# Performance work log

Hardware: AMD Instinct MI355X
Metric: run time of the kernel (lower is better)

Reference implementation:

```python
"""One inference step of a 2-layer hybrid decoder trunk (YOCO-style dual path).

Layer pattern (DEPTH layers, N_A = DEPTH // 2 pooling layers, then N_B = DEPTH - N_A MLA layers):
  A layer : h += pool_scale * GroupLinear(causal multi-scale mean pool(u) - u),  u = RMSNorm(h)
  B layer : h += MLA(RMSNorm(h)) attending to ONE shared compressed latent + rotary key,
            computed once from the stream after the last A layer (incl. its MLP and PLE add)
  every layer then: h += W2 relu(W1 RMSNorm(h))^2 ;  h += sigmoid(RMSNorm(h) Wg) * (p[i] Wp)
  final RMSNorm.

Inputs:
  x_prompt (BATCH, SEQ, D_MODEL), x_sample (DEC_BATCH, DEC_SEQ, D_MODEL)
  p_prompt (DEPTH, BATCH, SEQ, PLE_DIM), p_sample (DEPTH, DEC_BATCH, DEC_SEQ, PLE_DIM)
  state_pool (N_A, DEC_BATCH, POOL_BUF, D_MODEL): last POOL_BUF normalised pooling inputs
  cache_latent (N_POOL_PAGES, PAGE_SIZE, KV_RANK), cache_krope (N_POOL_PAGES, PAGE_SIZE, QK_ROPE): paged
  page_table (DEC_BATCH, PAST_LEN // PAGE_SIZE) int32, then the weights.

Returns the tuple
  (y_prompt (BATCH, SEQ, D_MODEL),
   y_sample (DEC_BATCH, DEC_SEQ, D_MODEL),
   pool_prompt (N_A, BATCH, POOL_BUF, D_MODEL),
   pool_sample (N_A, DEC_BATCH, POOL_BUF, D_MODEL),
   latent_prompt (BATCH, SEQ, KV_RANK), krope_prompt (BATCH, SEQ, QK_ROPE),
   latent_sample (DEC_BATCH, DEC_SEQ, KV_RANK), krope_sample (DEC_BATCH, DEC_SEQ, QK_ROPE))
"""
import math
import jax, jax.numpy as jnp
from jax import lax

D_MODEL = 1024
BATCH = 2
SEQ = 8192
DEPTH = 2
DEC_BATCH = 128
DEC_SEQ = 8
PAST_LEN = 8192
PAGE_SIZE = 128

N_A = DEPTH // 2
N_B = DEPTH - N_A
POOL_WINDOWS = (2, 4, 8, 16)
POOL_GROUPS = 4
POOL_GC = D_MODEL // POOL_GROUPS
POOL_BUF = max(POOL_WINDOWS) - 1
N_HEADS = D_MODEL // 128
Q_RANK = 3 * D_MODEL // 8
KV_RANK = D_MODEL // 4
QK_NOPE = 128
QK_ROPE = 64
V_DIM = 128
SM_SCALE = 1.0 / math.sqrt(QK_NOPE + QK_ROPE)
ROPE_THETA = 10000.0
D_FF = 4 * D_MODEL
PLE_DIM = 256
Q_BLOCK = 128
NORM_EPS = 1e-6
NEG_INF = -1e30


def _rmsnorm(x, g):
    xf = x.astype(jnp.float32)
    y = xf * lax.rsqrt(jnp.mean(xf * xf, axis=-1, keepdims=True) + NORM_EPS)
    return (y * g.astype(jnp.float32)).astype(x.dtype)


def _rope(x, pos):
    half = x.shape[-1] // 2
    inv_freq = jnp.power(ROPE_THETA, -jnp.arange(half, dtype=jnp.float32) / half)
    ang = pos.astype(jnp.float32)[:, None] * inv_freq[None, :]
    cos = jnp.cos(ang)[:, None, :]
    sin = jnp.sin(ang)[:, None, :]
    xf = x.astype(jnp.float32)
    x1, x2 = xf[..., :half], xf[..., half:]
    return jnp.concatenate([x1 * cos - x2 * sin, x2 * cos + x1 * sin], axis=-1).astype(x.dtype)


def _pool_mixer(u, buf, start_pos, w_grp, scale):
    T = u.shape[1]
    u_ext = jnp.concatenate([buf.astype(u.dtype), u], axis=1)
    cs = jnp.cumsum(u_ext.astype(jnp.float32), axis=1)
    cs = jnp.concatenate([jnp.zeros_like(cs[:, :1]), cs], axis=1)
    end = cs[:, POOL_BUF + 1:POOL_BUF + 1 + T]
    pos = start_pos + jnp.arange(T)
    uf = u.astype(jnp.float32)
    diffs = []
    for g, w in enumerate(POOL_WINDOWS):
        sl = slice(g * POOL_GC, (g + 1) * POOL_GC)
        win = end[..., sl] - cs[:, POOL_BUF + 1 - w:POOL_BUF + 1 - w + T, sl]
        cnt = jnp.minimum(pos + 1, w).astype(jnp.float32)[None, :, None]
        diffs.append(win / cnt - uf[..., sl])
    d = jnp.stack(diffs, axis=2).astype(u.dtype)
    mixed = jnp.einsum('btgc,gcd->btgd', d, w_grp).reshape(u.shape)
    return mixed * scale, u_ext[:, -POOL_BUF:]


def _shared_kv(h, pos, norm_kv, w_dkv, kv_norm):
    ckr = _rmsnorm(h, norm_kv) @ w_dkv
    c = _rmsnorm(ckr[..., :KV_RANK], kv_norm)
    kr = _rope(ckr[..., KV_RANK:][:, :, None, :], pos)[:, :, 0, :]
    return c, kr


def _mla_queries(u, pos, w_dq, q_norm, w_uq, w_uk):
    cq = _rmsnorm(u @ w_dq, q_norm)
    q = jnp.einsum('btr,rhe->bthe', cq, w_uq)
    q_lat = jnp.einsum('bthn,rhn->bthr', q[..., :QK_NOPE], w_uk)
    return q_lat, _rope(q[..., QK_NOPE:], pos)


def _latent_attend(q_lat, q_rope, parts):
    scores = []
    for c, kr, mask in parts:
        s = (jnp.einsum('bqhr,bkr->bhqk', q_lat, c)
             + jnp.einsum('bqhe,bke->bhqk', q_rope, kr)).astype(jnp.float32) * SM_SCALE
        if mask is not None:
            s = jnp.where(mask, s, NEG_INF)
        scores.append(s)
    probs = jax.nn.softmax(jnp.concatenate(scores, axis=-1), axis=-1)
    outs = []
    off = 0
    for c, _, _ in parts:
        n = c.shape[1]
        outs.append(jnp.einsum('bhqk,bkr->bqhr', probs[..., off:off + n].astype(c.dtype), c))
        off += n
    return sum(outs[1:], outs[0])


def _prompt_attention(q_lat, q_rope, c, kr):
    b, S = q_lat.shape[:2]
    nb = S // Q_BLOCK
    k_pos = jnp.arange(S)

    def blk(args):
        ql, qr, qpos = args
        mask = k_pos[None, :] <= qpos[:, None]
        return _latent_attend(ql, qr, [(c, kr, mask)])

    def split(a):
        return jnp.moveaxis(a.reshape((b, nb, Q_BLOCK) + a.shape[2:]), 1, 0)

    out = lax.map(blk, (split(q_lat), split(q_rope), k_pos.reshape(nb, Q_BLOCK)))
    return jnp.moveaxis(out, 0, 1).reshape((b, S) + out.shape[3:])


def _trunk(x, p, pool_state, past_c, past_kr, start_pos, w):
    T = x.shape[1]
    pos = start_pos + jnp.arange(T)
    h = x
    new_pool = []
    c = kr = None
    for i in range(DEPTH):
        u = _rmsnorm(h, w['norm_mix'][i])
        if i < N_A:
            mix, buf = _pool_mixer(u, pool_state[i], start_pos, w['pool_w'][i], w['pool_scale'][i])
            new_pool.append(buf)
        else:
            j = i - N_A
            q_lat, q_rope = _mla_queries(u, pos, w['w_dq'][j], w['q_norm'][j], w['w_uq'][j], w['w_uk'])
            if past_c is None:
                att = _prompt_attention(q_lat, q_rope, c, kr)
            else:
                causal = jnp.arange(T)[None, :] <= jnp.arange(T)[:, None]
                att = _latent_attend(q_lat, q_rope, [(past_c, past_kr, None), (c, kr, causal)])
            o = jnp.einsum('bqhr,rhv->bqhv', att, w['w_uv'])
            mix = jnp.einsum('bqhv,hvd->bqd', o, w['w_o'][j])
        h = h + mix
        a = jax.nn.relu(_rmsnorm(h, w['norm_mlp'][i]) @ w['w_up'][i])
        h = h + (a * a) @ w['w_down'][i]
        gate = jax.nn.sigmoid(_rmsnorm(h, w['norm_ple'][i]) @ w['w_ple_gate'][i])
        h = h + gate * (p[i] @ w['w_ple_proj'][i])
        if i == N_A - 1:
            c, kr = _shared_kv(h, pos, w['norm_kv'], w['w_dkv'], w['kv_norm'])
    return _rmsnorm(h, w['norm_final']), jnp.stack(new_pool), c, kr


def setup_inputs(seed: int = 0) -> dict:
    key = jax.random.key(seed)
    ks = iter(jax.random.split(key, 40))
    f32 = jnp.float32

    def nrm(shape, scale=1.0):
        return jax.random.normal(next(ks), shape, f32) * scale

    def gain(shape):
        return 1.0 + 0.1 * nrm(shape)

    n_pages = PAST_LEN // PAGE_SIZE
    n_pool = (DEC_BATCH * n_pages * 5) // 4
    page_table = jax.random.permutation(next(ks), n_pool)[:DEC_BATCH * n_pages]
    page_table = page_table.reshape(DEC_BATCH, n_pages).astype(jnp.int32)
    return {
        'x_prompt': nrm((BATCH, SEQ, D_MODEL)),
        'x_sample': nrm((DEC_BATCH, DEC_SEQ, D_MODEL)),
        'p_prompt': nrm((DEPTH, BATCH, SEQ, PLE_DIM)),
        'p_sample': nrm((DEPTH, DEC_BATCH, DEC_SEQ, PLE_DIM)),
        'state_pool': nrm((N_A, DEC_BATCH, POOL_BUF, D_MODEL)),
        'cache_latent': nrm((n_pool, PAGE_SIZE, KV_RANK)),
        'cache_krope': nrm((n_pool, PAGE_SIZE, QK_ROPE)),
        'page_table': page_table,
        'norm_mix': gain((DEPTH, D_MODEL)),
        'norm_mlp': gain((DEPTH, D_MODEL)),
        'norm_ple': gain((DEPTH, D_MODEL)),
        'pool_w': nrm((N_A, POOL_GROUPS, POOL_GC, POOL_GC), POOL_GC ** -0.5),
        'pool_scale': gain((N_A, D_MODEL)),
        'norm_kv': gain((D_MODEL,)),
        'w_dkv': nrm((D_MODEL, KV_RANK + QK_ROPE), D_MODEL ** -0.5),
        'kv_norm': gain((KV_RANK,)),
        'w_uk': nrm((KV_RANK, N_HEADS, QK_NOPE), KV_RANK ** -0.5),
        'w_uv': nrm((KV_RANK, N_HEADS, V_DIM), KV_RANK ** -0.5),
        'w_dq': nrm((N_B, D_MODEL, Q_RANK), D_MODEL ** -0.5),
        'q_norm': gain((N_B, Q_RANK)),
        'w_uq': nrm((N_B, Q_RANK, N_HEADS, QK_NOPE + QK_ROPE), Q_RANK ** -0.5),
        'w_o': nrm((N_B, N_HEADS, V_DIM, D_MODEL), (N_HEADS * V_DIM) ** -0.5),
        'w_up': nrm((DEPTH, D_MODEL, D_FF), D_MODEL ** -0.5),
        'w_down': nrm((DEPTH, D_FF, D_MODEL), D_FF ** -0.5),
        'w_ple_gate': nrm((DEPTH, D_MODEL, D_MODEL), D_MODEL ** -0.5),
        'w_ple_proj': nrm((DEPTH, PLE_DIM, D_MODEL), PLE_DIM ** -0.5),
        'norm_final': gain((D_MODEL,)),
    }


def reference(x_prompt, x_sample, p_prompt, p_sample, state_pool, cache_latent, cache_krope, page_table,
              norm_mix, norm_mlp, norm_ple, pool_w, pool_scale, norm_kv, w_dkv, kv_norm, w_uk, w_uv,
              w_dq, q_norm, w_uq, w_o, w_up, w_down, w_ple_gate, w_ple_proj, norm_final):
    w = dict(norm_mix=norm_mix, norm_mlp=norm_mlp, norm_ple=norm_ple, pool_w=pool_w,
             pool_scale=pool_scale, norm_kv=norm_kv, w_dkv=w_dkv, kv_norm=kv_norm, w_uk=w_uk,
             w_uv=w_uv, w_dq=w_dq, q_norm=q_norm, w_uq=w_uq, w_o=w_o, w_up=w_up, w_down=w_down,
             w_ple_gate=w_ple_gate, w_ple_proj=w_ple_proj, norm_final=norm_final)
    zero_pool = jnp.zeros((N_A, x_prompt.shape[0], POOL_BUF, D_MODEL), x_prompt.dtype)
    y_prompt, pool_prompt, latent_prompt, krope_prompt = _trunk(
        x_prompt, p_prompt, zero_pool, None, None, 0, w)
    b = page_table.shape[0]
    n_past = page_table.shape[1] * PAGE_SIZE
    past_c = cache_latent[page_table].reshape(b, n_past, KV_RANK)
    past_kr = cache_krope[page_table].reshape(b, n_past, QK_ROPE)
    y_sample, pool_sample, latent_sample, krope_sample = _trunk(
        x_sample, p_sample, state_pool, past_c, past_kr, PAST_LEN, w)
    return (y_prompt, y_sample, pool_prompt, pool_sample, latent_prompt, krope_prompt, latent_sample, krope_sample)
```

## Files before the change

kernel.hip:

```cpp
#include <hip/hip_runtime.h>
#include <cstdio>
#include <cstdint>

#ifndef MK_N_LAUNCHES
#define MK_N_LAUNCHES 1
#endif

#define GAS __attribute__((address_space(1)))
#define LAS __attribute__((address_space(3)))
typedef unsigned short bf16_t;
typedef short bf16x8 __attribute__((ext_vector_type(8)));
typedef float f32x4 __attribute__((ext_vector_type(4)));
typedef float f32x16 __attribute__((ext_vector_type(16)));
typedef unsigned u32x2 __attribute__((ext_vector_type(2)));
typedef unsigned u32x4 __attribute__((ext_vector_type(4)));

constexpr int D = 1024, FF = 4096, PLE = 256, SEQ = 8192, NBATCH = 2, DB = 128, DS = 8;
constexpr int MP = NBATCH * SEQ;
constexpr int MS = DB * DS;
constexpr int M = MP + MS;
constexpr int KVR = 256, ROPE = 64, QR = 384, NH = 8, NOPE = 128, VD = 128, QH = NOPE + ROPE;
constexpr int NDKVQ = 768;
constexpr int PAST = 8192, PAGE = 128, NPG = PAST / PAGE;
constexpr float EPS = 1e-6f;
// ... 550 lines not shown
                *(u32x2*)(qd + i0) = w1; *(u32x2*)(qd + 32 + i0) = w2; } }
    }
};

template <bool QPERM = false>
__device__ __forceinline__ void transpose_item(const float* W, const float* kscale, int K, int N, bf16_t* WT, int row_off, LAS float* scr, int item, int lane) {
    const int nblk = N / 32, kb = item / nblk, nb = item % nblk, k0 = 64 * kb, n0 = 32 * nb;
    { f32x4 v[8];
#pragma unroll
      for (int i = 0; i < 8; ++i) v[i] = *(const f32x4*)(W + (size_t)(k0 + (lane >> 3) + 8 * i) * N + n0 + (lane & 7) * 4);
#pragma unroll
      for (int i = 0; i < 8; ++i) { const int kk = (lane >> 3) + 8 * i; f32x4 x = v[i]; if (kscale) x = x * kscale[k0 + kk];
          LAS float* d = scr + kk * 33 + (lane & 7) * 4; d[0] = x.x; d[1] = x.y; d[2] = x.z; d[3] = x.w; } }
    LDS_WAIT(); asm volatile("" ::: "memory");
    const int c = lane & 7;
#pragma unroll
    for (int j = 0; j < 4; ++j) { const int n = (lane >> 3) + 8 * j; const LAS float* s = scr + (8 * c) * 33 + n;
        u32x4 o; o.x = pk2(s[0 * 33], s[1 * 33]); o.y = pk2(s[2 * 33], s[3 * 33]); o.z = pk2(s[4 * 33], s[5 * 33]); o.w = pk2(s[6 * 33], s[7 * 33]);
        *(u32x4*)(WT + (size_t)(row_off + (QPERM ? qperm(n0 + n) : n0 + n)) * K + k0 + 8 * c) = o; }
    LDS_WAIT(); asm volatile("" ::: "memory");
}

constexpr int AK_PITCH = 400, AK_BUF = 64 * AK_PITCH;
constexpr int AV_PITCH = 136, AV_BUF = 128 * AV_PITCH;
constexpr int AV_OFF = 2 * AK_BUF, AQ_OFF = AV_OFF + 2 * AV_BUF;
static_assert(AQ_OFF + 256 * 144 <= RING_BYTES, "attention LDS");
__device__ __forceinline__ void attn_prompt_unit(const bf16_t* __restrict__ qbuf, const bf16_t* __restrict__ Kf, const bf16_t* __restrict__ Vt, bf16_t* __restrict__ obuf,
                                                 int b, int h, int qb, LAS unsigned char* lds, int tid, int wave, int lane) {
    const int r32 = lane & 31, g = lane >> 5;
    const int t_lo = qb * 256 + wave * 32, trow = t_lo + r32;
    bf16x8 qf[8];
    { const bf16_t* qp = qbuf + (size_t)(b * SEQ + trow) * (NH * QH) + h * QH + 8 * g;
      __syncthreads();
#pragma unroll
      for (int ks = 8; ks < 12; ++ks) *(LAS bf16x8*)(lds + AQ_OFF + (wave * 32 + r32) * 144 + (2 * (ks - 8) + g) * 16) = *(const bf16x8*)(qp + 16 * ks);
#pragma unroll
      for (int ks = 0; ks < 8; ++ks) qf[ks] = *(const bf16x8*)(qp + 16 * ks);
#pragma unroll
      for (int ks = 0; ks < 8; ++ks) asm volatile("" : "+v"(qf[ks])); }
    f32x16 O[4];
#pragma unroll
    for (int i = 0; i < 4; ++i)
#pragma unroll
        for (int j = 0; j < 16; ++j) O[i][j] = 0.f;
    float mrun = -1e30f, lrun = 0.f;
    const bf16_t* Kb = Kf + (size_t)(b * NH + h) * SEQ * QH;
    const bf16_t* Vb = Vt + (size_t)(b * NH + h) * VD * SEQ;
    const int NT = (qb + 1) * 4;
    int kl_off[3], vl_off[2]; size_t vg_off[2];
#pragma unroll
    for (int e = 0; e < 3; ++e) kl_off[e] = (tid >> 3) * AK_PITCH + ((tid & 7) + 8 * e) * 16;
#pragma unroll
    for (int e = 0; e < 2; ++e) { const int c = tid + 512 * e; vl_off[e] = AV_OFF + (c >> 3) * AV_PITCH + (c & 7) * 16; vg_off[e] = (size_t)(c >> 3) * SEQ + (c & 7) * 8; }
    u32x4 kst[3], vst[2];
#define AT_LOAD(j) do { _Pragma("unroll") for (int e = 0; e < 3; ++e) kst[e] = *(const u32x4*)(Kb + (size_t)(64 * (j) + (tid >> 3)) * QH + ((tid & 7) + 8 * e) * 8); \
                        _Pragma("unroll") for (int e = 0; e < 2; ++e) vst[e] = *(const u32x4*)(Vb + vg_off[e] + 64 * (j)); } while (0)
#define AT_WRITE(buf) do { _Pragma("unroll") for (int e = 0; e < 3; ++e) *(LAS u32x4*)(lds + (buf) * AK_BUF + kl_off[e]) = kst[e]; \
                           _Pragma("unroll") for (int e = 0; e < 2; ++e) { *(LAS u32x2*)(lds + (buf) * AV_BUF + vl_off[e]) = (u32x2){vst[e].x, vst[e].y}; *(LAS u32x2*)(lds + (buf) * AV_BUF + vl_off[e] + 8) = (u32x2){vst[e].z, vst[e].w}; } } while (0)
    AT_LOAD(0); AT_WRITE(0);
    __syncthreads();
    for (int j = 0; j < NT; ++j) {
        const int buf = j & 1;
        if (j + 1 < NT) AT_LOAD(j + 1);
        if (64 * j <= t_lo + 31) {
            f32x16 S0, S1;
#pragma unroll
            for (int i = 0; i < 16; ++i) { S0[i] = 0.f; S1[i] = 0.f; }
            const LAS unsigned char* kl = lds + buf * AK_BUF + r32 * AK_PITCH + g * 16;
            const LAS unsigned char* ql = lds + AQ_OFF + (wave * 32 + r32) * 144 + g * 16;
            bf16x8 ka[3][2], qr_[3];
#define AT_KLD(ks) do { ka[(ks) % 3][0] = *(const LAS bf16x8*)(kl + (ks) * 32); ka[(ks) % 3][1] = *(const LAS bf16x8*)(kl + 32 * AK_PITCH + (ks) * 32); \
                        if ((ks) >= 8) qr_[(ks) % 3] = *(const LAS bf16x8*)(ql + ((ks) - 8) * 32); } while (0)
            AT_KLD(0); AT_KLD(1);
#pragma unroll
            for (int ks = 0; ks < 12; ++ks) {
                if (ks + 2 < 12) AT_KLD(ks + 2);
                __builtin_amdgcn_sched_barrier(0);
                const bf16x8 qb_ = (ks < 8) ? qf[ks < 8 ? ks : 0] : qr_[ks % 3];
                S0 = __builtin_amdgcn_mfma_f32_32x32x16_bf16(ka[ks % 3][0], qb_, S0, 0, 0, 0);
                S1 = __builtin_amdgcn_mfma_f32_32x32x16_bf16(ka[ks % 3][1], qb_, S1, 0, 0, 0);
                __builtin_amdgcn_sched_barrier(0);
            }
#undef AT_KLD
            if (64 * j + 63 > t_lo) {
                asm volatile("" ::: "memory");
#pragma unroll
                for (int i = 0; i < 16; ++i) { const int key = 64 * j + crow(i, g); if (key > trow) S0[i] = -1e30f; if (key + 32 > trow) S1[i] = -1e30f; }
            }
            float mx = S0[0];
#pragma unroll
            for (int i = 1; i < 16; ++i) mx = fmaxf(mx, S0[i]);
#pragma unroll
            for (int i = 0; i < 16; ++i) mx = fmaxf(mx, S1[i]);
            mx = fmaxf(mx, __shfl_xor(mx, 32)) * CEXP;
            if (__any(mx > mrun + 11.5f)) {
                const float mnew = fmaxf(mrun, mx), alpha = __builtin_amdgcn_exp2f(mrun - mnew);
                mrun = mnew; lrun *= alpha;
#pragma unroll
                for (int vt = 0; vt < 4; ++vt)
#pragma unroll
                    for (int i = 0; i < 16; ++i) O[vt][i] *= alpha;
            }
            float ps = 0.f;
#pragma unroll
            for (int i = 0; i < 16; ++i) { S0[i] = __builtin_amdgcn_exp2f(S0[i] * CEXP - mrun); S1[i] = __builtin_amdgcn_exp2f(S1[i] * CEXP - mrun); ps += S0[i] + S1[i]; }
            lrun += ps;
            bf16x8 pf[4];
            { float tmp[8];
#pragma unroll
              for (int s2 = 0; s2 < 4; ++s2) {
#pragma unroll
                for (int i = 0; i < 8; ++i) tmp[i] = (s2 < 2) ? S0[8 * (s2 & 1) + i] : S1[8 * (s2 & 1) + i];
                pf[s2] = pack8(tmp); } }
            const LAS unsigned char* vl = lds + AV_OFF + buf * AV_BUF + r32 * AV_PITCH + g * 8;
            u32x4 fa[4], fb[4];
#define AT_VLD(dst, vt) do { _Pragma("unroll") for (int s2 = 0; s2 < 4; ++s2) { const u32x2 lo_ = *(const LAS u32x2*)(vl + (vt) * 32 * AV_PITCH + s2 * 32), hi_ = *(const LAS u32x2*)(vl + (vt) * 32 * AV_PITCH + s2 * 32 + 16); dst[s2] = (u32x4){lo_.x, lo_.y, hi_.x, hi_.y}; } } while (0)
#define AT_VMM(src, vt) do { _Pragma("unroll") for (int s2 = 0; s2 < 4; ++s2) O[vt] = __builtin_amdgcn_mfma_f32_32x32x16_bf16(__builtin_bit_cast(bf16x8, src[s2]), pf[s2], O[vt], 0, 0, 0); } while (0)
            AT_VLD(fa, 0); AT_VLD(fb, 1); __builtin_amdgcn_sched_barrier(0);
            AT_VMM(fa, 0); __builtin_amdgcn_sched_barrier(0);
            AT_VLD(fa, 2); __builtin_amdgcn_sched_barrier(0);
            AT_VMM(fb, 1); __builtin_amdgcn_sched_barrier(0);
            AT_VLD(fb, 3); __builtin_amdgcn_sched_barrier(0);
            AT_VMM(fa, 2); __builtin_amdgcn_sched_barrier(0);
            AT_VMM(fb, 3);
#undef AT_VLD
#undef AT_VMM
        }
        if (j + 1 < NT) AT_WRITE(buf ^ 1);
        __syncthreads();
    }
#undef AT_LOAD
#undef AT_WRITE
    const float ltot = lrun + __shfl_xor(lrun, 32), inv = 1.0f / ltot;
    bf16_t* op = obuf + (size_t)(b * SEQ + trow) * D + h * VD + 4 * g;
#pragma unroll
    for (int vt = 0; vt < 4; ++vt)
#pragma unroll
        for (int jq = 0; jq < 4; ++jq) {
            u32x2 w; w.x = pk2(O[vt][4 * jq] * inv, O[vt][4 * jq + 1] * inv); w.y = pk2(O[vt][4 * jq + 2] * inv, O[vt][4 * jq + 3] * inv);
            *(u32x2*)(op + 32 * vt + 8 * jq) = w;
        }
}

typedef short s16x4 __attribute__((ext_vector_type(4)));
constexpr int SA_KR = 32768, SA_BUF = 32768 + 64 * 144, SA_QR = 2 * SA_BUF, SA_QI = SA_QR + 64 * 144, SA_QI_PITCH = 528, SA_OI = 69632;
static_assert(SA_OI >= 65536 + 1024 && SA_OI + 64 * SA_QI_PITCH <= MISC_OFF, "O image");
static_assert(SA_QI + 64 * SA_QI_PITCH <= MISC_OFF, "sample attention LDS");
__device__ __forceinline__ int sa_off(int row, int ch) { return 256 * row + 16 * (ch ^ (((row & 3) << 2) | ((row >> 2) & 3))); }
__device__ __forceinline__ void sattn_item(const Params& P, int b, int half, LAS unsigned char* lds, int tid, int wave, int lane) {
    unsigned char* ws = P.ws;
    const int r32 = lane & 31, g = lane >> 5;
    const bool is_cmp = wave < 4;
    const int qt = wave & 1, kb = (wave >> 1) & 1;
    f32x4 sA[20], sB[20];
    const int ptv = ((const int*)P.in[I_PT])[b * NPG + half * 32 + (lane & 31)];
    const float* clat = P.in[I_CLAT]; const float* ckr = P.in[I_CKR];
#define SA_GL(e) ((((lz_ + 256 * (e)) >> 5) * KVR) + ((lz_ + 256 * (e)) & 31) * 8)
#define SA_LL(e) (((((lz_ + 256 * (e)) & 31) >> 4) * 16384) + sa_off((lz_ + 256 * (e)) >> 5, (lz_ + 256 * (e)) & 15))
#define SA_GR(e) (((lz_ + 256 * (e)) >> 3) * ROPE + ((lz_ + 256 * (e)) & 7) * 8)
#define SA_LR(e) (SA_KR + ((lz_ + 256 * (e)) >> 3) * 144 + ((lz_ + 256 * (e)) & 7) * 16)
#define SA_LOAD(S, j) do { int lz_ = tid - 256; asm volatile("" : "+v"(lz_)); const int pg_ = __builtin_amdgcn_readlane(ptv, (j) >> 1); const size_t prow_ = (size_t)pg_ * PAGE + (((j) & 1) << 6); \
        const float* lat_ = clat + prow_ * KVR; const float* kro_ = ckr + prow_ * ROPE; \
        _Pragma("unroll") for (int e = 0; e < 8; ++e) { S[2 * e] = *(const f32x4*)(lat_ + SA_GL(e)); S[2 * e + 1] = *(const f32x4*)(lat_ + SA_GL(e) + 4); } \
        _Pragma("unroll") for (int e = 0; e < 2; ++e) { S[16 + 2 * e] = *(const f32x4*)(kro_ + SA_GR(e)); S[17 + 2 * e] = *(const f32x4*)(kro_ + SA_GR(e) + 4); } } while (0)
#define SA_WRITE(S, bufo) do { int lz_ = tid - 256; asm volatile("" : "+v"(lz_)); \
        _Pragma("unroll") for (int e = 0; e < 8; ++e) *(LAS bf16x8*)(lds + (bufo) + SA_LL(e)) = pack8v(S[2 * e], S[2 * e + 1]); \
        _Pragma("unroll") for (int e = 0; e < 2; ++e) *(LAS bf16x8*)(lds + (bufo) + SA_LR(e)) = pack8v(S[16 + 2 * e], S[17 + 2 * e]); } while (0)
    bf16x8 qf[8];

    __syncthreads();
    *(LAS u32x4*)(lds + SA_QR + (tid >> 3) * 144 + (tid & 7) * 16) = *(const u32x4*)((const bf16_t*)(ws + WS_QS) + ((size_t)b * 64 + (tid >> 3)) * 320 + KVR + (tid & 7) * 8);
    if (!is_cmp) { SA_LOAD(sA, 0); }
    {
      const bf16_t* qn = (const bf16_t*)(ws + WS_QBUF) + (size_t)(MP + b * DS + (r32 & 7)) * (NH * QH) + wave * QH + 8 * g;
      bf16x8 an[8];
#pragma unroll
      for (int ks = 0; ks < 8; ++ks) { u32x4 z = {0u, 0u, 0u, 0u}; if (r32 < DS) z = *(const u32x4*)(qn + 16 * ks); an[ks] = __builtin_bit_cast(bf16x8, z); }
      const bf16_t* wk = (const bf16_t*)(ws + WS_WUKB) + (size_t)r32 * 1024 + wave * NOPE + 8 * g;
#pragma unroll 2
      for (int nt = 0; nt < 8; ++nt) {
          f32x16 acc;
#pragma unroll
          for (int i = 0; i < 16; ++i) acc[i] = 0.f;
#pragma unroll
          for (int ks = 0; ks < 8; ++ks) acc = __builtin_amdgcn_mfma_f32_32x32x16_bf16(an[ks], *(const bf16x8*)(wk + (size_t)(32 * nt) * 1024 + 16 * ks), acc, 0, 0, 0);
#pragma unroll
          for (int i = 0; i < 4; ++i) *(LAS bf16_t*)(lds + SA_QI + ((i + 4 * g) * 8 + wave) * SA_QI_PITCH + (32 * nt + r32) * 2) = (bf16_t)f2bf(acc[i]);
      } }
    __syncthreads();
    if (is_cmp) {
#pragma unroll
        for (int ks = 0; ks < 8; ++ks) qf[ks] = *(const LAS bf16x8*)(lds + SA_QI + (32 * qt + r32) * SA_QI_PITCH + (16 * ks + 8 * g) * 2);
#pragma unroll
        for (int ks = 0; ks < 8; ++ks) asm volatile("" : "+v"(qf[ks]));
    } else { SA_LOAD(sB, 1); SA_WRITE(sA, 0); }
    __syncthreads();

#define SA_COMPUTE(j, bufo) do { \
        const LAS unsigned char* kb_ = lds + (bufo); \
        f32x16 S0; \
        _Pragma("unroll") for (int i = 0; i < 16; ++i) S0[i] = 0.f; \
        int r32v = r32; asm volatile("" : "+v"(r32v)); \
        const int x_ = ((r32v & 3) << 2) | ((r32v >> 2) & 3); \
        const int krow = 256 * (r32v + 32 * kb) + 16 * ((g ^ x_) & 1), krope = SA_KR + (r32v + 32 * kb) * 144 + g * 16; \
        const LAS unsigned char* qrl = lds + SA_QR + (32 * qt + r32v) * 144 + g * 16; const LAS unsigned char* qil = lds + SA_QI + (32 * qt + r32v) * SA_QI_PITCH + g * 16; \
        _Pragma("unroll") for (int ks = 0; ks < 20; ++ks) { \
            const int o0 = (ks < 16) ? ((ks >> 3) * 16384 + krow + 32 * ((ks & 7) ^ (x_ >> 1))) : (krope + 32 * (ks - 16)); \
            const bf16x8 a0 = *(const LAS bf16x8*)(kb_ + o0); \
            bf16x8 qb_; if (ks < 8) qb_ = qf[ks < 8 ? ks : 0]; else if (ks < 16) qb_ = *(const LAS bf16x8*)(qil + 32 * ks); else qb_ = *(const LAS bf16x8*)(qrl + 32 * (ks - 16)); \
            S0 = __builtin_amdgcn_mfma_f32_32x32x16_bf16(a0, qb_, S0, 0, 0, 0); } \
        if ((j) == 64) { const int tok = (32 * qt + r32) >> 3; asm volatile("" ::: "memory"); \
            _Pragma("unroll") for (int i = 0; i < 16; ++i) { const int key = 32 * kb + crow(i, g); if (key > tok || key >= DS) S0[i] = -1e30f; } } \
        float mx = S0[0]; \
        _Pragma("unroll") for (int i = 1; i < 16; ++i) mx = fmaxf(mx, S0[i]); \
        mx = fmaxf(mx, __shfl_xor(mx, 32)) * CEXP; \
        if (__any(mx > mrun + 11.5f)) { const float mnew = fmaxf(mrun, mx), alpha = __builtin_amdgcn_exp2f(mrun - mnew); mrun = mnew; lrun *= alpha; \
            _Pragma("unroll") for (int vt = 0; vt < 8; ++vt) _Pragma("unroll") for (int i = 0; i < 16; ++i) O[vt][i] *= alpha; } \
        float ps = 0.f; \
        _Pragma("unroll") for (int i = 0; i < 16; ++i) { S0[i] = __builtin_amdgcn_exp2f(S0[i] * CEXP - mrun); ps += S0[i]; } \
        lrun += ps; \
        bf16x8 pf[2]; \
        { float tmp[8]; \
          _Pragma("unroll") for (int s2 = 0; s2 < 2; ++s2) { \
            _Pragma("unroll") for (int i = 0; i < 8; ++i) tmp[i] = S0[8 * s2 + i]; \
            pf[s2] = pack8(tmp); } } \
        int lnv = lane; asm volatile("" : "+v"(lnv)); \
        const int li = lnv & 15, q_ = li >> 2, p_ = li & 3, vsub = (lnv >> 4) & 1, gg = lnv >> 5; \
        _Pragma("unroll") for (int vt = 0; vt < 8; ++vt) { \
            const LAS unsigned char* vb_ = kb_ + (vt >> 2) * 16384 + 8192 * kb; \
            const int c0 = 4 * (vt & 3) + 2 * vsub + (p_ >> 1); \
            const int blo = 256 * (4 * gg + q_) + 16 * (c0 ^ ((q_ << 2) | gg)) + 8 * (p_ & 1); \
            const int bhi = 256 * (4 * gg + q_ + 8) + 16 * (c0 ^ ((q_ << 2) | (gg + 2))) + 8 * (p_ & 1); \
            _Pragma("unroll") for (int s2 = 0; s2 < 2; ++s2) { \
                const s16x4 lo = __builtin_amdgcn_ds_read_tr16_b64_v4i16((LAS s16x4*)(vb_ + blo + 4096 * s2)); \
                const s16x4 hi = __builtin_amdgcn_ds_read_tr16_b64_v4i16((LAS s16x4*)(vb_ + bhi + 4096 * s2)); \
                const bf16x8 af = {lo[0], lo[1], lo[2], lo[3], hi[0], hi[1], hi[2], hi[3]}; \
                O[vt] = __builtin_amdgcn_mfma_f32_32x32x16_bf16(af, pf[s2], O[vt], 0, 0, 0); } } } while (0)
#define SA_LOADER(j, SF, SN, bufn) do { \
        if ((j) + 2 < 64) SA_LOAD(SF, (j) + 2); \
        if ((j) + 1 < 64) SA_WRITE(SN, bufn); \
        else if ((j) + 1 == 64 && half == 1) { \
            const bf16_t* cbn = (const bf16_t*)(ws + WS_CB) + (size_t)(MP + b * DS) * KVR; const bf16_t* krn = (const bf16_t*)(ws + WS_KRBS) + (size_t)(b * DS) * ROPE; \
            int lz_ = tid - 256; asm volatile("" : "+v"(lz_)); \
            _Pragma("unroll") for (int e = 0; e < 8; ++e) { const int key = (lz_ + 256 * e) >> 5; u32x4 z = {0u, 0u, 0u, 0u}; if (key < DS) z = *(const u32x4*)(cbn + SA_GL(e)); *(LAS u32x4*)(lds + (bufn) + SA_LL(e)) = z; } \
            _Pragma("unroll") for (int e = 0; e < 2; ++e) { const int key = (lz_ + 256 * e) >> 3; u32x4 z = {0u, 0u, 0u, 0u}; if (key < DS) z = *(const u32x4*)(krn + SA_GR(e)); *(LAS u32x4*)(lds + (bufn) + SA_LR(e)) = z; } } } while (0)
#define SA_BAR() do { asm volatile("s_waitcnt lgkmcnt(0)" ::: "memory"); __builtin_amdgcn_s_barrier(); asm volatile("" ::: "memory"); } while (0)
    float* ml = (float*)(ws + WS_ML) + (size_t)(b * 2 + half) * 64 * 2;
    if (is_cmp) {
        f32x16 O[8];
#pragma unroll
        for (int vt = 0; vt < 8; ++vt)
#pragma unroll
            for (int i = 0; i < 16; ++i) O[vt][i] = 0.f;
        float mrun = -1e30f, lrun = 0.f;
        int bo = 0;
        for (int j = 0; j < 64; ++j) {
            SA_COMPUTE(j, bo);
            bo = SA_BUF - bo;
            SA_BAR();
        }
        if (half == 1) { SA_COMPUTE(64, bo); SA_BAR(); }
        LAS float* xo = (LAS float*)(lds + qt * 32768); LAS float* xm = (LAS float*)(lds + 65536 + qt * 512);
        if (kb == 1) { xm[2 * lane] = mrun; xm[2 * lane + 1] = lrun;
#pragma unroll
            for (int vt = 0; vt < 8; ++vt)
#pragma unroll
                for (int i = 0; i < 16; ++i) xo[(vt * 16 + i) * 64 + lane] = O[vt][i]; }
        SA_BAR();
        if (kb == 0) {
            const float m1 = xm[2 * lane], l1 = xm[2 * lane + 1], mm = fmaxf(mrun, m1);
            const float a0 = __builtin_amdgcn_exp2f(mrun - mm), a1 = __builtin_amdgcn_exp2f(m1 - mm);
            const float ll = lrun * a0 + l1 * a1, lt = ll + __shfl_xor(ll, 32);
            const int q = 32 * qt + r32;
            if (g == 0) { ml[q * 2] = mm; ml[q * 2 + 1] = lt; }
#pragma unroll
            for (int vt = 0; vt < 8; ++vt) {
                float o[16];
#pragma unroll
                for (int i = 0; i < 16; ++i) o[i] = O[vt][i] * a0 + xo[(vt * 16 + i) * 64 + lane] * a1;
#pragma unroll
                for (int jq = 0; jq < 4; ++jq) { u32x2 w; w.x = pk2(o[4 * jq], o[4 * jq + 1]); w.y = pk2(o[4 * jq + 2], o[4 * jq + 3]);
                    *(LAS u32x2*)(lds + SA_OI + q * SA_QI_PITCH + (32 * vt + 8 * jq + 4 * g) * 2) = w; }
            }
        }
    } else {
        for (int j = 0; j < 64; j += 2) {
            SA_LOADER(j, sA, sB, SA_BUF);
            SA_BAR();
            SA_LOADER(j + 1, sB, sA, 0);
            SA_BAR();
        }
        if (half == 1) SA_BAR();
        SA_BAR();
    }
#undef SA_BAR
#undef SA_LOAD
#undef SA_WRITE
#undef SA_COMPUTE
#undef SA_LOADER
#undef SA_GL
#undef SA_LL
#undef SA_GR
#undef SA_LR
    float* parto = (float*)(ws + WS_PART) + (size_t)(b * 2 + half) * 64 * 128;
    __syncthreads();
    { bf16x8 ao[16];
#pragma unroll
      for (int ks = 0; ks < 16; ++ks) { u32x4 z = {0u, 0u, 0u, 0u}; if (r32 < DS) z = *(const LAS u32x4*)(lds + SA_OI + (r32 * 8 + wave) * SA_QI_PITCH + (16 * ks + 8 * g) * 2); ao[ks] = __builtin_bit_cast(bf16x8, z); }
      const bf16_t* wv = (const bf16_t*)(ws + WS_WUVT) + (size_t)(wave * VD + r32) * KVR + 8 * g;
#pragma unroll 2
      for (int nt = 0; nt < 4; ++nt) {
          f32x16 acc;
#pragma unroll
          for (int i = 0; i < 16; ++i) acc[i] = 0.f;
#pragma unroll
          for (int ks = 0; ks < 16; ++ks) acc = __builtin_amdgcn_mfma_f32_32x32x16_bf16(ao[ks], *(const bf16x8*)(wv + (size_t)(32 * nt) * KVR + 16 * ks), acc, 0, 0, 0);
#pragma unroll
          for (int i = 0; i < 4; ++i) parto[(size_t)((i + 4 * g) * 8 + wave) * 128 + 32 * nt + r32] = acc[i];
      } }
}

template <int W>
__device__ __forceinline__ void pool_chunk(const float* __restrict__ xr, int rvb, f32x4 gn, int col, int t0, bf16_t* __restrict__ drow) {
    f32x4 ring[W - 1]; f32x4 sum = {0.f, 0.f, 0.f, 0.f};
#pragma unroll
    for (int i = W - 1; i >= 1; --i) { f32x4 u = {0.f, 0.f, 0.f, 0.f};
        if (t0 - i >= 0) u = *(const f32x4*)(xr - (size_t)i * D + col) * __builtin_bit_cast(float, __builtin_amdgcn_readlane(rvb, 15 - i));
        ring[(W - 1 - i) % (W - 1)] = u; sum += u; }
#pragma unroll
    for (int r = 0; r < 16; ++r) {
        const f32x4 u = *(const f32x4*)(xr + (size_t)r * D + col) * __builtin_bit_cast(float, __builtin_amdgcn_readlane(rvb, 15 + r));
        sum += u;
        const int t = t0 + r; const float icnt = 1.0f / (float)((t + 1) < W ? (t + 1) : W);
        const f32x4 dd = (sum * icnt - u) * gn;
        u32x2 o; o.x = pk2(dd.x, dd.y); o.y = pk2(dd.z, dd.w);
        *(u32x2*)(drow + (size_t)r * D + col) = o;
        sum -= ring[r % (W - 1)]; ring[r % (W - 1)] = u;
    }
}
constexpr int NPH = 17;
__global__ void __launch_bounds__(512, 2) yoco_fwd(Params P) {
    extern __shared__ __attribute__((aligned(16))) unsigned char lds_raw[];
    LAS unsigned char* lds = (LAS unsigned char*)lds_raw;
    volatile LAS unsigned* MISC = (volatile LAS unsigned*)(lds + MISC_OFF);
    const int tid = threadIdx.x, lane = tid & 63, wave = __builtin_amdgcn_readfirstlane(tid >> 6);
    const int G = gridDim.x; const int bx = blockIdx.x; const int vcu = (G % 8 == 0) ? (bx % 8) * (G / 8) + bx / 8 : bx;
    unsigned char* ws = P.ws; float* out = P.out;
    for (int u = tid; u < 64; u += 512) MISC[u] = 0u;
    __syncthreads();
    XcdBarrier bar; bar.bar = (unsigned*)(ws + WS_CTL) + CW_BAR; bar.x = 0; bar.st = nullptr;
    if (MK_N_LAUNCHES == 1) bar = xcd_barrier_post((unsigned*)(ws + WS_CTL) + CW_BAR, MISC + 8);
    const int lo = P.ph_lo, hi = P.ph_hi;
#ifndef PH_MASK
#define PH_MASK 0xFFFFFFFFu
#endif
#define IN(k) (((PH_MASK >> (k)) & 1u) && lo <= (k) && (k) < hi)
#define SEAM(k) do { if (IN(k) && IN((k) + 1)) xcd_barrier(bar); } while (0)
#define SEAM2(k, kn) do { if (IN(k) && IN(kn)) xcd_barrier(bar); } while (0)
    const int gw = vcu * 8 + wave, NGW = G * 8;
    const int gtid = vcu * 512 + tid, NGT = G * 512;

#define wpool ((bf16_t*)(ws + WS_WPOOL))
#define wup ((bf16_t*)(ws + WS_WUP))
#define wdown ((bf16_t*)(ws + WS_WDOWN))
#define wgate ((bf16_t*)(ws + WS_WGATE))
#define wproj ((bf16_t*)(ws + WS_WPROJ))
#define wdkvq ((bf16_t*)(ws + WS_WDKVQ))
#define wuq ((bf16_t*)(ws + WS_WUQ))
#define wukt ((bf16_t*)(ws + WS_WUKT))
#define wuvt ((bf16_t*)(ws + WS_WUVT))
#define wukb ((bf16_t*)(ws + WS_WUKB))
#define wo ((bf16_t*)(ws + WS_WO))
#define cs ((float*)(ws + WS_CS))
#define rstd0 ((float*)(ws + WS_RSTD0))
#define dbuf ((bf16_t*)(ws + WS_DBUF))
#define pb ((bf16_t*)(ws + WS_PB))
#define hbA ((bf16_t*)(ws + WS_HBA))
#define hbB ((bf16_t*)(ws + WS_HBB))
#define ssq ((float*)(ws + WS_SSQ))
#define abuf ((bf16_t*)(ws + WS_ABUF))
#define proj ((bf16_t*)(ws + WS_PROJ))
#define raw ((float*)(ws + WS_RAW))
#define cb ((bf16_t*)(ws + WS_CB))
#define krbs ((bf16_t*)(ws + WS_KRBS))
#define cqb ((bf16_t*)(ws + WS_CQB))
#define rstdq ((float*)(ws + WS_RSTDQ))
#define qbuf ((bf16_t*)(ws + WS_QBUF))
#define qs ((bf16_t*)(ws + WS_QS))
#define kfull ((bf16_t*)(ws + WS_KFULL))
#define vt ((bf16_t*)(ws + WS_VT))
#define obuf ((bf16_t*)(ws + WS_OBUF))
    constexpr size_t SSQ_V = (size_t)M * 16;

    if (IN(0)) {
        LAS float* scr = (LAS float*)(lds + wave * 16384);
        int it = gw;
#define TI(W_, ks_, K_, N_, WT_, ro_) { const int n_items = ((K_) / 64) * ((N_) / 32); for (; it < n_items; it += NGW) transpose_item(W_, ks_, K_, N_, WT_, ro_, scr, it, lane); it -= n_items; }
        TI(P.in[I_POOLW] + 0 * 65536, nullptr, 256, 256, wpool, 0) TI(P.in[I_POOLW] + 1 * 65536, nullptr, 256, 256, wpool, 256)
        TI(P.in[I_POOLW] + 2 * 65536, nullptr, 256, 256, wpool, 512) TI(P.in[I_POOLW] + 3 * 65536, nullptr, 256, 256, wpool, 768)
        TI(P.in[I_WUP], P.in[I_NMLP], D, FF, wup, 0) TI(P.in[I_WUP] + (size_t)D * FF, P.in[I_NMLP] + D, D, FF, wup + (size_t)FF * D, 0)
        TI(P.in[I_WDOWN], nullptr, FF, D, wdown, 0) TI(P.in[I_WDOWN] + (size_t)D * FF, nullptr, FF, D, wdown + (size_t)FF * D, 0)
        TI(P.in[I_WGATE], P.in[I_NPLE], D, D, wgate, 0) TI(P.in[I_WGATE] + (size_t)D * D, P.in[I_NPLE] + D, D, D, wgate + (size_t)D * D, 0)
        TI(P.in[I_WPROJ], nullptr, PLE, D, wproj, 0) TI(P.in[I_WPROJ] + (size_t)PLE * D, nullptr, PLE, D, wproj + (size_t)PLE * D, 0)
        TI(P.in[I_WDKV], P.in[I_NKV], D, 320, wdkvq, 0) TI(P.in[I_WDQ], P.in[I_NMIX] + D, D, QR, wdkvq, 320)
        { const int n_items = (QR / 64) * (NH * QH / 32); for (; it < n_items; it += NGW) transpose_item<true>(P.in[I_WUQ], P.in[I_QN], QR, NH * QH, wuq, 0, scr, it, lane); it -= n_items; }
        TI(P.in[I_WUK], nullptr, KVR, 1024, wukt, 0) TI(P.in[I_WUV], nullptr, KVR, 1024, wuvt, 0)
        TI(P.in[I_WO], nullptr, D, D, wo, 0)
#undef TI
        for (int i = gtid; i < 64 * D / 8; i += NGT) *(u32x4*)(wdkvq + (size_t)704 * D + (size_t)i * 8) = (u32x4){0u, 0u, 0u, 0u};
        for (int i = gtid; i < 256 * 1024 / 8; i += NGT) { const f32x4 a = *(const f32x4*)(P.in[I_WUK] + (size_t)i * 8), c = *(const f32x4*)(P.in[I_WUK] + (size_t)i * 8 + 4); *(bf16x8*)(wukb + (size_t)i * 8) = pack8v(a, c); }
        for (int i = gtid; i < NPOS * 32; i += NGT) { const int pos = i >> 5, f = i & 31; const double inv = exp2(-(double)f * (13.287712379549449 / 32.0)); const double ang = (double)pos * inv;
            double sn, cn; sincos(ang, &sn, &cn); cs[(size_t)pos * 64 + f] = (float)cn; cs[(size_t)pos * 64 + 32 + f] = (float)sn; }
        for (int i = gtid; i < 2 * M * PLE / 8; i += NGT) { const int li = i / (M * PLE / 8), r8 = i % (M * PLE / 8); const size_t e = (size_t)r8 * 8; const int row = (int)(e / PLE), c = (int)(e % PLE);
            const float* src = row < MP ? P.in[I_PP] + ((size_t)li * MP + row) * PLE + c : P.in[I_PS] + ((size_t)li * MS + (row - MP)) * PLE + c;
            *(bf16x8*)(pb + ((size_t)li * M + row) * PLE + c) = pack8v(*(const f32x4*)src, *(const f32x4*)(src + 4)); }
        for (int row0 = gw; row0 < M; row0 += 2 * NGW) {
            f32x4 v[2][4];
#pragma unroll
            for (int rr = 0; rr < 2; ++rr) { const int row = row0 + rr * NGW; if (row < M) { const float* xr = row < MP ? P.in[I_XP] + (size_t)row * D : P.in[I_XS] + (size_t)(row - MP) * D;
#pragma unroll
                for (int j = 0; j < 4; ++j) v[rr][j] = ((const f32x4*)xr)[lane + 64 * j]; } }
#pragma unroll
            for (int rr = 0; rr < 2; ++rr) { const int row = row0 + rr * NGW; if (row < M) {
                float s = 0.f;
#pragma unroll
                for (int j = 0; j < 4; ++j) s += (v[rr][j].x * v[rr][j].x + v[rr][j].y * v[rr][j].y) + (v[rr][j].z * v[rr][j].z + v[rr][j].w * v[rr][j].w);
                const float rstd = 1.0f / sqrtf(wave_sum(s) * (1.0f / D) + EPS);
                if (lane == 0) rstd0[row] = rstd;
                float* po = nullptr;
                if (row < MP) { const int b = row >> 13, t = row & (SEQ - 1); if (t >= SEQ - 15) po = out + O_PP + ((size_t)b * 15 + (t - (SEQ - 15))) * D; }
                else { const int rs_ = row - MP, b = rs_ >> 3, t = rs_ & 7; po = out + O_PS + ((size_t)b * 15 + 7 + t) * D; }
                if (po) {
#pragma unroll
                    for (int j = 0; j < 4; ++j) { const f32x4 gn = ((const f32x4*)P.in[I_NMIX])[lane + 64 * j]; ((f32x4*)po)[lane + 64 * j] = v[rr][j] * rstd * gn; } }
            } }
        }
        for (int i = gtid; i < DB * 7 * D / 4; i += NGT) { const int b = i / (7 * D / 4), r = (i / (D / 4)) % 7, c = i % (D / 4);
            ((f32x4*)(out + O_PS + ((size_t)b * 15 + r) * D))[c] = ((const f32x4*)(P.in[I_SPOOL] + ((size_t)b * 15 + 8 + r) * D))[c]; }
    }
    SEAM(0);
    if (IN(1)) {
        for (int it = gw; it < (MP / 16) * 2; it += NGW) {
            const int chunk = it >> 1, hs = it & 1, row0 = chunk * 16, t0 = row0 & (SEQ - 1);
            const float rv = (lane < 31 && t0 - 15 + lane >= 0) ? rstd0[row0 - 15 + lane] : 0.f;
            const int rvb = __builtin_bit_cast(int, rv);
            const float* xr = P.in[I_XP] + (size_t)row0 * D; bf16_t* dr = dbuf + (size_t)row0 * D;
            if (hs == 0) { pool_chunk<2>(xr, rvb, *(const f32x4*)(P.in[I_NMIX] + 4 * lane), 4 * lane, t0, dr);
                           pool_chunk<16>(xr, rvb, *(const f32x4*)(P.in[I_NMIX] + 768 + 4 * lane), 768 + 4 * lane, t0, dr); }
            else         { pool_chunk<4>(xr, rvb, *(const f32x4*)(P.in[I_NMIX] + 256 + 4 * lane), 256 + 4 * lane, t0, dr);
                           pool_chunk<8>(xr, rvb, *(const f32x4*)(P.in[I_NMIX] + 512 + 4 * lane), 512 + 4 * lane, t0, dr); }
        }
        for (int row = MP + gw; row < M; row += NGW) {
            const bool isp = row < MP; const int t = isp ? (row & (SEQ - 1)) : ((row - MP) & 7); const int bs = isp ? 0 : ((row - MP) >> 3);
            const float* sp = P.in[I_SPOOL] + (size_t)bs * 15 * D;
            const float* xr = isp ? P.in[I_XP] + (size_t)row * D : P.in[I_XS] + (size_t)(row - MP) * D;
            const float rv = (lane < 16 && t - lane >= 0) ? rstd0[row - lane] : 0.f;
// ... 207 lines not shown
```

Baseline: 1.718 ms.

## Deepen sample-attention KV prefetch and software-pipeline LDS loads with MFMAs

The loader waves in the decode attention item now prefetch the paged latent/rope cache in half-block chunks through four register stages, two blocks ahead instead of one, using precomputed byte offsets. The compute waves stop holding Q fragments in registers; they stream K and Q from LDS three steps ahead of each MFMA and interleave the transposed V reads with the PV MFMAs, using sched_barrier to fix the order. The aim is to hide global-load and LDS latency in the memory-bound decode attention, at the cost of more loader registers and a rigid instruction schedule.

```diff
diff --git a/kernel.hip b/kernel.hip
--- a/kernel.hip
+++ b/kernel.hip
@@ -726,25 +726,17 @@
     const int r32 = lane & 31, g = lane >> 5;
     const bool is_cmp = wave < 4;
     const int qt = wave & 1, kb = (wave >> 1) & 1;
-    f32x4 sA[20], sB[20];
     const int ptv = ((const int*)P.in[I_PT])[b * NPG + half * 32 + (lane & 31)];
     const float* clat = P.in[I_CLAT]; const float* ckr = P.in[I_CKR];
-#define SA_GL(e) ((((lz_ + 256 * (e)) >> 5) * KVR) + ((lz_ + 256 * (e)) & 31) * 8)
-#define SA_LL(e) (((((lz_ + 256 * (e)) & 31) >> 4) * 16384) + sa_off((lz_ + 256 * (e)) >> 5, (lz_ + 256 * (e)) & 15))
-#define SA_GR(e) (((lz_ + 256 * (e)) >> 3) * ROPE + ((lz_ + 256 * (e)) & 7) * 8)
-#define SA_LR(e) (SA_KR + ((lz_ + 256 * (e)) >> 3) * 144 + ((lz_ + 256 * (e)) & 7) * 16)
-#define SA_LOAD(S, j) do { int lz_ = tid - 256; asm volatile("" : "+v"(lz_)); const int pg_ = __builtin_amdgcn_readlane(ptv, (j) >> 1); const size_t prow_ = (size_t)pg_ * PAGE + (((j) & 1) << 6); \
-        const float* lat_ = clat + prow_ * KVR; const float* kro_ = ckr + prow_ * ROPE; \
-        _Pragma("unroll") for (int e = 0; e < 8; ++e) { S[2 * e] = *(const f32x4*)(lat_ + SA_GL(e)); S[2 * e + 1] = *(const f32x4*)(lat_ + SA_GL(e) + 4); } \
-        _Pragma("unroll") for (int e = 0; e < 2; ++e) { S[16 + 2 * e] = *(const f32x4*)(kro_ + SA_GR(e)); S[17 + 2 * e] = *(const f32x4*)(kro_ + SA_GR(e) + 4); } } while (0)
-#define SA_WRITE(S, bufo) do { int lz_ = tid - 256; asm volatile("" : "+v"(lz_)); \
-        _Pragma("unroll") for (int e = 0; e < 8; ++e) *(LAS bf16x8*)(lds + (bufo) + SA_LL(e)) = pack8v(S[2 * e], S[2 * e + 1]); \
-        _Pragma("unroll") for (int e = 0; e < 2; ++e) *(LAS bf16x8*)(lds + (bufo) + SA_LR(e)) = pack8v(S[16 + 2 * e], S[17 + 2 * e]); } while (0)
-    bf16x8 qf[8];
-
+#define SA_LOAD(S, h) do { const int pg_ = __builtin_amdgcn_readlane(ptv, (h) >> 2); const size_t prow_ = (size_t)pg_ * PAGE + (((h) & 3) << 5); \
+        const char* lat_ = (const char*)(clat + prow_ * KVR); const char* kro_ = (const char*)(ckr + prow_ * ROPE); \
+        _Pragma("unroll") for (int e = 0; e < 4; ++e) { S[2 * e] = *(const f32x4*)(lat_ + glb[e]); S[2 * e + 1] = *(const f32x4*)(lat_ + glb[e] + 16); } \
+        S[8] = *(const f32x4*)(kro_ + grb); S[9] = *(const f32x4*)(kro_ + grb + 16); } while (0)
+#define SA_WRITE(S, bufo, hh) do { \
+        _Pragma("unroll") for (int e = 0; e < 4; ++e) *(LAS bf16x8*)(lds + (bufo) + llb[e][hh]) = pack8v(S[2 * e], S[2 * e + 1]); \
+        *(LAS bf16x8*)(lds + (bufo) + lrb[hh]) = pack8v(S[8], S[9]); asm volatile("" ::: "memory"); } while (0)
     __syncthreads();
     *(LAS u32x4*)(lds + SA_QR + (tid >> 3) * 144 + (tid & 7) * 16) = *(const u32x4*)((const bf16_t*)(ws + WS_QS) + ((size_t)b * 64 + (tid >> 3)) * 320 + KVR + (tid & 7) * 8);
-    if (!is_cmp) { SA_LOAD(sA, 0); }
     {
       const bf16_t* qn = (const bf16_t*)(ws + WS_QBUF) + (size_t)(MP + b * DS + (r32 & 7)) * (NH * QH) + wave * QH + 8 * g;
       bf16x8 an[8];
@@ -762,14 +754,18 @@
           for (int i = 0; i < 4; ++i) *(LAS bf16_t*)(lds + SA_QI + ((i + 4 * g) * 8 + wave) * SA_QI_PITCH + (32 * nt + r32) * 2) = (bf16_t)f2bf(acc[i]);
       } }
     __syncthreads();
-    if (is_cmp) {
-#pragma unroll
-        for (int ks = 0; ks < 8; ++ks) qf[ks] = *(const LAS bf16x8*)(lds + SA_QI + (32 * qt + r32) * SA_QI_PITCH + (16 * ks + 8 * g) * 2);
-#pragma unroll
-        for (int ks = 0; ks < 8; ++ks) asm volatile("" : "+v"(qf[ks]));
-    } else { SA_LOAD(sB, 1); SA_WRITE(sA, 0); }
-    __syncthreads();
-
+#define SA_KLD(ks) do { const int o0_ = ((ks) < 16) ? (((ks) >> 3) * 16384 + krow + 32 * (((ks) & 7) ^ (x_ >> 1))) : (krope + 32 * ((ks) - 16)); \
+        ka_[(ks) & 3] = *(const LAS bf16x8*)(kb_ + o0_); \
+        qa_[(ks) & 3] = ((ks) < 16) ? *(const LAS bf16x8*)(qil + 32 * (ks)) : *(const LAS bf16x8*)(qrl + 32 * ((ks) - 16)); } while (0)
+#define SA_VLD(dst, vt) do { const LAS unsigned char* vb_ = kb_ + ((vt) >> 2) * 16384 + 8192 * kb; \
+        const int c0_ = 4 * ((vt) & 3) + 2 * vsub + (p_ >> 1); \
+        const int blo_ = 256 * (4 * gg + q_) + 16 * (c0_ ^ ((q_ << 2) | gg)) + 8 * (p_ & 1); \
+        const int bhi_ = 256 * (4 * gg + q_ + 8) + 16 * (c0_ ^ ((q_ << 2) | (gg + 2))) + 8 * (p_ & 1); \
+        _Pragma("unroll") for (int s2 = 0; s2 < 2; ++s2) { \
+            const s16x4 lo_ = __builtin_amdgcn_ds_read_tr16_b64_v4i16((LAS s16x4*)(vb_ + blo_ + 4096 * s2)); \
+            const s16x4 hi_ = __builtin_amdgcn_ds_read_tr16_b64_v4i16((LAS s16x4*)(vb_ + bhi_ + 4096 * s2)); \
+            dst[s2] = (bf16x8){lo_[0], lo_[1], lo_[2], lo_[3], hi_[0], hi_[1], hi_[2], hi_[3]}; } } while (0)
+#define SA_VMM(src, vt) do { _Pragma("unroll") for (int s2 = 0; s2 < 2; ++s2) O[vt] = __builtin_amdgcn_mfma_f32_32x32x16_bf16(src[s2], pf[s2], O[vt], 0, 0, 0); } while (0)
 #define SA_COMPUTE(j, bufo) do { \
         const LAS unsigned char* kb_ = lds + (bufo); \
         f32x16 S0; \
@@ -778,11 +774,13 @@
         const int x_ = ((r32v & 3) << 2) | ((r32v >> 2) & 3); \
         const int krow = 256 * (r32v + 32 * kb) + 16 * ((g ^ x_) & 1), krope = SA_KR + (r32v + 32 * kb) * 144 + g * 16; \
         const LAS unsigned char* qrl = lds + SA_QR + (32 * qt + r32v) * 144 + g * 16; const LAS unsigned char* qil = lds + SA_QI + (32 * qt + r32v) * SA_QI_PITCH + g * 16; \
+        bf16x8 ka_[4], qa_[4]; \
+        SA_KLD(0); SA_KLD(1); SA_KLD(2); \
         _Pragma("unroll") for (int ks = 0; ks < 20; ++ks) { \
-            const int o0 = (ks < 16) ? ((ks >> 3) * 16384 + krow + 32 * ((ks & 7) ^ (x_ >> 1))) : (krope + 32 * (ks - 16)); \
-            const bf16x8 a0 = *(const LAS bf16x8*)(kb_ + o0); \
-            bf16x8 qb_; if (ks < 8) qb_ = qf[ks < 8 ? ks : 0]; else if (ks < 16) qb_ = *(const LAS bf16x8*)(qil + 32 * ks); else qb_ = *(const LAS bf16x8*)(qrl + 32 * (ks - 16)); \
-            S0 = __builtin_amdgcn_mfma_f32_32x32x16_bf16(a0, qb_, S0, 0, 0, 0); } \
+            if (ks + 3 < 20) SA_KLD(ks + 3); \
+            __builtin_amdgcn_sched_barrier(0); \
+            S0 = __builtin_amdgcn_mfma_f32_32x32x16_bf16(ka_[ks & 3], qa_[ks & 3], S0, 0, 0, 0); \
+            __builtin_amdgcn_sched_barrier(0); } \
         if ((j) == 64) { const int tok = (32 * qt + r32) >> 3; asm volatile("" ::: "memory"); \
             _Pragma("unroll") for (int i = 0; i < 16; ++i) { const int key = 32 * kb + crow(i, g); if (key > tok || key >= DS) S0[i] = -1e30f; } } \
         float mx = S0[0]; \
@@ -790,6 +788,10 @@
         mx = fmaxf(mx, __shfl_xor(mx, 32)) * CEXP; \
         if (__any(mx > mrun + 11.5f)) { const float mnew = fmaxf(mrun, mx), alpha = __builtin_amdgcn_exp2f(mrun - mnew); mrun = mnew; lrun *= alpha; \
             _Pragma("unroll") for (int vt = 0; vt < 8; ++vt) _Pragma("unroll") for (int i = 0; i < 16; ++i) O[vt][i] *= alpha; } \
+        int lnv = lane; asm volatile("" : "+v"(lnv)); \
+        const int li = lnv & 15, q_ = li >> 2, p_ = li & 3, vsub = (lnv >> 4) & 1, gg = lnv >> 5; \
+        bf16x8 fa_[2], fb_[2]; \
+        SA_VLD(fa_, 0); SA_VLD(fb_, 1);                        \
         float ps = 0.f; \
         _Pragma("unroll") for (int i = 0; i < 16; ++i) { S0[i] = __builtin_amdgcn_exp2f(S0[i] * CEXP - mrun); ps += S0[i]; } \
         lrun += ps; \
@@ -798,29 +800,27 @@
           _Pragma("unroll") for (int s2 = 0; s2 < 2; ++s2) { \
             _Pragma("unroll") for (int i = 0; i < 8; ++i) tmp[i] = S0[8 * s2 + i]; \
             pf[s2] = pack8(tmp); } } \
-        int lnv = lane; asm volatile("" : "+v"(lnv)); \
-        const int li = lnv & 15, q_ = li >> 2, p_ = li & 3, vsub = (lnv >> 4) & 1, gg = lnv >> 5; \
-        _Pragma("unroll") for (int vt = 0; vt < 8; ++vt) { \
-            const LAS unsigned char* vb_ = kb_ + (vt >> 2) * 16384 + 8192 * kb; \
-            const int c0 = 4 * (vt & 3) + 2 * vsub + (p_ >> 1); \
-            const int blo = 256 * (4 * gg + q_) + 16 * (c0 ^ ((q_ << 2) | gg)) + 8 * (p_ & 1); \
-            const int bhi = 256 * (4 * gg + q_ + 8) + 16 * (c0 ^ ((q_ << 2) | (gg + 2))) + 8 * (p_ & 1); \
-            _Pragma("unroll") for (int s2 = 0; s2 < 2; ++s2) { \
-                const s16x4 lo = __builtin_amdgcn_ds_read_tr16_b64_v4i16((LAS s16x4*)(vb_ + blo + 4096 * s2)); \
-                const s16x4 hi = __builtin_amdgcn_ds_read_tr16_b64_v4i16((LAS s16x4*)(vb_ + bhi + 4096 * s2)); \
-                const bf16x8 af = {lo[0], lo[1], lo[2], lo[3], hi[0], hi[1], hi[2], hi[3]}; \
-                O[vt] = __builtin_amdgcn_mfma_f32_32x32x16_bf16(af, pf[s2], O[vt], 0, 0, 0); } } } while (0)
-#define SA_LOADER(j, SF, SN, bufn) do { \
-        if ((j) + 2 < 64) SA_LOAD(SF, (j) + 2); \
-        if ((j) + 1 < 64) SA_WRITE(SN, bufn); \
+        __builtin_amdgcn_sched_barrier(0); \
+        SA_VMM(fa_, 0); __builtin_amdgcn_sched_barrier(0); SA_VLD(fa_, 2); __builtin_amdgcn_sched_barrier(0); \
+        SA_VMM(fb_, 1); __builtin_amdgcn_sched_barrier(0); SA_VLD(fb_, 3); __builtin_amdgcn_sched_barrier(0); \
+        SA_VMM(fa_, 2); __builtin_amdgcn_sched_barrier(0); SA_VLD(fa_, 4); __builtin_amdgcn_sched_barrier(0); \
+        SA_VMM(fb_, 3); __builtin_amdgcn_sched_barrier(0); SA_VLD(fb_, 5); __builtin_amdgcn_sched_barrier(0); \
+        SA_VMM(fa_, 4); __builtin_amdgcn_sched_barrier(0); SA_VLD(fa_, 6); __builtin_amdgcn_sched_barrier(0); \
+        SA_VMM(fb_, 5); __builtin_amdgcn_sched_barrier(0); SA_VLD(fb_, 7); __builtin_amdgcn_sched_barrier(0); \
+        SA_VMM(fa_, 6); __builtin_amdgcn_sched_barrier(0); \
+        SA_VMM(fb_, 7); } while (0)
+#define SA_LOADER(j, SX, SY, bufn) do { \
+        if ((j) + 1 < 64) { SA_WRITE(SX, bufn, 0); if (2 * (j) + 6 < 128) SA_LOAD(SX, 2 * (j) + 6); SA_WRITE(SY, bufn, 1); if (2 * (j) + 7 < 128) SA_LOAD(SY, 2 * (j) + 7); } \
         else if ((j) + 1 == 64 && half == 1) { \
-            const bf16_t* cbn = (const bf16_t*)(ws + WS_CB) + (size_t)(MP + b * DS) * KVR; const bf16_t* krn = (const bf16_t*)(ws + WS_KRBS) + (size_t)(b * DS) * ROPE; \
-            int lz_ = tid - 256; asm volatile("" : "+v"(lz_)); \
-            _Pragma("unroll") for (int e = 0; e < 8; ++e) { const int key = (lz_ + 256 * e) >> 5; u32x4 z = {0u, 0u, 0u, 0u}; if (key < DS) z = *(const u32x4*)(cbn + SA_GL(e)); *(LAS u32x4*)(lds + (bufn) + SA_LL(e)) = z; } \
-            _Pragma("unroll") for (int e = 0; e < 2; ++e) { const int key = (lz_ + 256 * e) >> 3; u32x4 z = {0u, 0u, 0u, 0u}; if (key < DS) z = *(const u32x4*)(krn + SA_GR(e)); *(LAS u32x4*)(lds + (bufn) + SA_LR(e)) = z; } } } while (0)
+            const char* cbn = (const char*)((const bf16_t*)(ws + WS_CB) + (size_t)(MP + b * DS) * KVR); const char* krn = (const char*)((const bf16_t*)(ws + WS_KRBS) + (size_t)(b * DS) * ROPE); \
+            const int lz_ = tid - 256; \
+            _Pragma("unroll") for (int hh = 0; hh < 2; ++hh) { \
+                _Pragma("unroll") for (int e = 0; e < 4; ++e) { const int key = ((lz_ + 256 * e) >> 5) + 32 * hh; u32x4 z = {0u, 0u, 0u, 0u}; if (key < DS) z = *(const u32x4*)(cbn + (glb[e] >> 1)); *(LAS u32x4*)(lds + (bufn) + llb[e][hh]) = z; } \
+                { const int key = (lz_ >> 3) + 32 * hh; u32x4 z = {0u, 0u, 0u, 0u}; if (key < DS) z = *(const u32x4*)(krn + (grb >> 1)); *(LAS u32x4*)(lds + (bufn) + lrb[hh]) = z; } } } } while (0)
 #define SA_BAR() do { asm volatile("s_waitcnt lgkmcnt(0)" ::: "memory"); __builtin_amdgcn_s_barrier(); asm volatile("" ::: "memory"); } while (0)
     float* ml = (float*)(ws + WS_ML) + (size_t)(b * 2 + half) * 64 * 2;
     if (is_cmp) {
+        SA_BAR();
         f32x16 O[8];
 #pragma unroll
         for (int vt = 0; vt < 8; ++vt)
@@ -858,10 +858,23 @@
             }
         }
     } else {
+        unsigned glb[4], llb[4][2], grb, lrb[2];
+        { const int lz_ = tid - 256;
+#pragma unroll
+          for (int e = 0; e < 4; ++e) { const int gi = lz_ + 256 * e, key = gi >> 5, cg = gi & 31; glb[e] = (unsigned)(key * KVR + cg * 8) * 4u;
+#pragma unroll
+              for (int hh = 0; hh < 2; ++hh) llb[e][hh] = (unsigned)((cg >> 4) * 16384 + sa_off(key + 32 * hh, cg & 15)); }
+          grb = (unsigned)((lz_ >> 3) * ROPE + (lz_ & 7) * 8) * 4u;
+#pragma unroll
+          for (int hh = 0; hh < 2; ++hh) lrb[hh] = (unsigned)(SA_KR + ((lz_ >> 3) + 32 * hh) * 144 + (lz_ & 7) * 16); }
+        f32x4 s0[10], s1[10], s2[10], s3[10];
+        SA_LOAD(s0, 0); SA_LOAD(s1, 1); SA_LOAD(s2, 2); SA_LOAD(s3, 3);
+        SA_WRITE(s0, 0, 0); SA_LOAD(s0, 4); SA_WRITE(s1, 0, 1); SA_LOAD(s1, 5);
+        SA_BAR();
         for (int j = 0; j < 64; j += 2) {
-            SA_LOADER(j, sA, sB, SA_BUF);
+            SA_LOADER(j, s2, s3, SA_BUF);
             SA_BAR();
-            SA_LOADER(j + 1, sB, sA, 0);
+            SA_LOADER(j + 1, s0, s1, 0);
             SA_BAR();
         }
         if (half == 1) SA_BAR();
@@ -871,11 +884,11 @@
 #undef SA_LOAD
 #undef SA_WRITE
 #undef SA_COMPUTE
+#undef SA_KLD
+#undef SA_VLD
+#undef SA_VMM
 #undef SA_LOADER
-#undef SA_GL
-#undef SA_LL
-#undef SA_GR
-#undef SA_LR
+
     float* parto = (float*)(ws + WS_PART) + (size_t)(b * 2 + half) * 64 * 128;
     __syncthreads();
     { bf16x8 ao[16];
```

After: 1.674 ms. -2.6%, faster.
